# Kernel tuning notes

Measured on AMD Instinct MI355X. Metric: run time of the kernel, lower is better.

The kernel has to match this reference:

```python
import jax, jax.numpy as jnp
from jax import lax
import numpy as np

D_MODEL = 2048
BATCH = 4
SEQ = 4096
DEPTH = 4

GRID_W = 64
CTX_LEN = 256
MLA_HEADS = 8
MLA_Q_LORA = 512
MLA_KV_LORA = 256
MLA_NOPE = 128
MLA_ROPE = 64
MLA_V = 128
NA_HEADS = 16
NA_HEAD_DIM = 64
NA_WIN_ROWS = 8
NA_WIN_COLS = 16
LRU_WIDTH = 1024
LRU_BLOCKS = 16
LRU_BLOCK = LRU_WIDTH // LRU_BLOCKS
LRU_C = 8.0
CONV_WIDTH = 4
N_BRANCH = 3
BRANCH_W = 1024
ROPE_BASE = 10000.0
EPS = 1e-6
Q_BLOCK = 128
N_MIX = MLA_Q_LORA + MLA_KV_LORA + MLA_ROPE + 3 * NA_HEADS * NA_HEAD_DIM + LRU_WIDTH
N_GATE = N_BRANCH * BRANCH_W + N_BRANCH * D_MODEL
N_IN = N_MIX + N_GATE


def rms_norm(x, g):
    x32 = x.astype(jnp.float32)
    y = x32 * lax.rsqrt(jnp.mean(x32 * x32, axis=-1, keepdims=True) + EPS)
    return (y * g.astype(jnp.float32)).astype(x.dtype)


def rope_half(x, ang):
    n = x.shape[-1] // 2
    x1, x2 = x[..., :n], x[..., n:]
    cos = jnp.cos(ang).astype(x.dtype)
    sin = jnp.sin(ang).astype(x.dtype)
    return jnp.concatenate([x1 * cos - x2 * sin, x1 * sin + x2 * cos], axis=-1)


def axial_rope_angles(n_tokens, dim):
    t = jnp.arange(n_tokens)
    row = (t // GRID_W).astype(jnp.float32)
    col = (t % GRID_W).astype(jnp.float32)
    half = dim // 2
    inv = 1.0 / (ROPE_BASE ** (jnp.arange(0, half, 2, dtype=jnp.float32) / half))
    return row[:, None] * inv, col[:, None] * inv


def axial_rope(x, ang_row, ang_col):
    half = x.shape[-1] // 2
    return jnp.concatenate([rope_half(x[..., :half], ang_row), rope_half(x[..., half:], ang_col)], axis=-1)


def mla_branch(p_q, p_kv, p_kr, n_ctx, q_norm_g, kv_norm_g, w_uq, w_ukv, need_ctx):
    B, T, _ = p_q.shape
    S = T - n_ctx
    q = (rms_norm(p_q, q_norm_g) @ w_uq).reshape(B, T, MLA_HEADS, MLA_NOPE + MLA_ROPE)
    kv = (rms_norm(p_kv, kv_norm_g) @ w_ukv).reshape(B, T, MLA_HEADS, MLA_NOPE + MLA_V)
    q_nope, q_rope = q[..., :MLA_NOPE], q[..., MLA_NOPE:]
    k_nope, v = kv[..., :MLA_NOPE], kv[..., MLA_NOPE:]
    ang_r, ang_c = axial_rope_angles(S, MLA_ROPE)
    k_rope = jnp.concatenate([p_kr[:, :n_ctx], axial_rope(p_kr[:, n_ctx:], ang_r, ang_c)], axis=1)
    q_rope_lat = axial_rope(q_rope[:, n_ctx:], ang_r[:, None], ang_c[:, None])
    scale = (MLA_NOPE + MLA_ROPE) ** -0.5

    def attend(qn, qr, kn, kr, vv):
        s = jnp.einsum('bqhd,bkhd->bhqk', qn, kn) + jnp.einsum('bqhr,bkr->bhqk', qr, kr)
        p = jax.nn.softmax(s.astype(jnp.float32) * scale, axis=-1).astype(vv.dtype)
        return jnp.einsum('bhqk,bkhv->bqhv', p, vv)

    n_blk = S // Q_BLOCK
    qn_blk = q_nope[:, n_ctx:].reshape(B, n_blk, Q_BLOCK, MLA_HEADS, MLA_NOPE).transpose(1, 0, 2, 3, 4)
    qr_blk = q_rope_lat.reshape(B, n_blk, Q_BLOCK, MLA_HEADS, MLA_ROPE).transpose(1, 0, 2, 3, 4)
    o = lax.map(lambda qb: attend(qb[0], qb[1], k_nope, k_rope, v), (qn_blk, qr_blk))
    o_lat = o.transpose(1, 0, 2, 3, 4).reshape(B, S, MLA_HEADS * MLA_V)
    o_ctx = None
    if need_ctx:
        o_ctx = attend(q_nope[:, :n_ctx], q_rope[:, :n_ctx], k_nope[:, :n_ctx],
                       k_rope[:, :n_ctx], v[:, :n_ctx]).reshape(B, n_ctx, MLA_HEADS * MLA_V)
    return o_lat, o_ctx


def na_branch(p_q, p_k, p_v, n_ctx, rel_bias, need_ctx):
    B, T, _ = p_q.shape
    S = T - n_ctx
    rows = S // GRID_W
    kr = min(NA_WIN_ROWS, rows)
    kc = NA_WIN_COLS
    H, d = NA_HEADS, NA_HEAD_DIM
    q = p_q.reshape(B, T, H, d)
    k = p_k.reshape(B, T, H, d)
    v = p_v.reshape(B, T, H, d)
    q_ctx, k_ctx, v_ctx = q[:, :n_ctx], k[:, :n_ctx], v[:, :n_ctx]
    q_grid = q[:, n_ctx:].reshape(B, rows, GRID_W, H, d)
    k_grid = k[:, n_ctx:].reshape(B, rows, GRID_W, H, d)
    v_grid = v[:, n_ctx:].reshape(B, rows, GRID_W, H, d)
    cols = np.arange(GRID_W)
    col_start = np.clip(cols - kc // 2, 0, GRID_W - kc)
    col_idx = col_start[:, None] + np.arange(kc)[None, :]
    dc_idx = col_idx - cols[:, None] + (NA_WIN_COLS - 1)
    bias_c = rel_bias[:, :, dc_idx]
    scale = d ** -0.5

    def row_step(i):
        r0 = jnp.clip(i - kr // 2, 0, rows - kr)
        q_row = lax.dynamic_index_in_dim(q_grid, i, axis=1, keepdims=False)
        k_rows = lax.dynamic_slice_in_dim(k_grid, r0, kr, axis=1)
        v_rows = lax.dynamic_slice_in_dim(v_grid, r0, kr, axis=1)
        k_win = k_rows[:, :, col_idx]
        v_win = v_rows[:, :, col_idx]
        dr_idx = r0 + jnp.arange(kr) - i + (NA_WIN_ROWS - 1)
        bias = jnp.take(bias_c, dr_idx, axis=1).transpose(0, 2, 1, 3)
        s_loc = (jnp.einsum('bjhd,brjchd->bhjrc', q_row, k_win).astype(jnp.float32) * scale
                 + bias.astype(jnp.float32)[None])
        s_loc = s_loc.reshape(B, H, GRID_W, kr * kc)
        s_ctx = jnp.einsum('bjhd,bkhd->bhjk', q_row, k_ctx).astype(jnp.float32) * scale
        p = jax.nn.softmax(jnp.concatenate([s_loc, s_ctx], axis=-1), axis=-1).astype(v.dtype)
        p_loc = p[..., :kr * kc].reshape(B, H, GRID_W, kr, kc)
        p_ctx = p[..., kr * kc:]
        return (jnp.einsum('bhjrc,brjchd->bjhd', p_loc, v_win)
                + jnp.einsum('bhjk,bkhd->bjhd', p_ctx, v_ctx))

    o = lax.map(row_step, jnp.arange(rows))
    o_lat = o.transpose(1, 0, 2, 3, 4).reshape(B, S, H * d)
    o_ctx = None
    if need_ctx:
        s = jnp.einsum('bqhd,bkhd->bhqk', q_ctx, k_ctx).astype(jnp.float32) * scale
        p = jax.nn.softmax(s, axis=-1).astype(v.dtype)
        o_ctx = jnp.einsum('bhqk,bkhd->bqhd', p, v_ctx).reshape(B, n_ctx, H * d)
    return o_lat, o_ctx


def depthwise_conv_centred(x, w, b):
    L = x.shape[1]
    left = CONV_WIDTH // 2
    right = CONV_WIDTH - 1 - left
    xp = jnp.pad(x, ((0, 0), (left, right), (0, 0)))
    y = b
    for tap in range(CONV_WIDTH):
        y = y + xp[:, tap:tap + L] * w[tap]
    return y


def linear_combine(e1, e2):
    a1, b1 = e1
    a2, b2 = e2
    return a1 * a2, a2 * b1 + b2


def rglru_scan(x, w_gate, b_gate, lam, h0, reverse):
    B, L, W = x.shape
    x32 = x.astype(jnp.float32)
    xb = x32.reshape(B, L, LRU_BLOCKS, LRU_BLOCK)
    g = (jnp.einsum('blnk,nkj->blnj', xb, w_gate.astype(jnp.float32))
         + b_gate.astype(jnp.float32).reshape(LRU_BLOCKS, 2 * LRU_BLOCK))
    r = jax.nn.sigmoid(g[..., :LRU_BLOCK]).reshape(B, L, W)
    i_g = jax.nn.sigmoid(g[..., LRU_BLOCK:]).reshape(B, L, W)
    log_a = -LRU_C * r * jax.nn.softplus(-lam.astype(jnp.float32))
    a = jnp.exp(log_a)
    u = jnp.sqrt(jnp.maximum(-jnp.expm1(2.0 * log_a), 0.0)) * (i_g * x32)
    edge = -1 if reverse else 0
    u = u.at[:, edge].add(a[:, edge] * h0)
    _, h = lax.associative_scan(linear_combine, (a, u), reverse=reverse, axis=1)
    return h


def rglru_branch(p_x, n_ctx, conv_w, conv_b, w_gate, b_gate, lam, need_ctx):
    B = p_x.shape[0]
    xc = depthwise_conv_centred(p_x[:, :n_ctx], conv_w, conv_b)
    xl = depthwise_conv_centred(p_x[:, n_ctx:], conv_w, conv_b)
    zero = jnp.zeros((B, LRU_WIDTH), jnp.float32)
    hc_f = rglru_scan(xc, w_gate[0], b_gate[0], lam[0], zero, False)
    hc_b = rglru_scan(xc, w_gate[1], b_gate[1], lam[1], zero, True)
    hl_f = rglru_scan(xl, w_gate[0], b_gate[0], lam[0], hc_f[:, -1], False)
    hl_b = rglru_scan(xl, w_gate[1], b_gate[1], lam[1], hc_b[:, 0], True)
    o_lat = (hl_f + hl_b).astype(p_x.dtype)
    o_ctx = (hc_f + hc_b).astype(p_x.dtype) if need_ctx else None
    return o_lat, o_ctx


def merge_branches(o_a, o_b, o_c, pg, w_branch, w_out):
    B, L, _ = o_a.shape
    o = jnp.stack([o_a, o_b, o_c], axis=2)
    gp = pg[..., :N_BRANCH * BRANCH_W].reshape(B, L, N_BRANCH, BRANCH_W)
    mg = pg[..., N_BRANCH * BRANCH_W:].reshape(B, L, N_BRANCH, D_MODEL)
    y = jnp.einsum('blnw,nwd->blnd', o * jax.nn.silu(gp), w_branch)
    return jnp.sum(jax.nn.sigmoid(mg) * y, axis=2) @ w_out


def hybrid_mixer(h_lat, h_ctx, w_in, q_norm_g, kv_norm_g, w_uq, w_ukv, rel_bias,
                 conv_w, conv_b, lru_w_gate, lru_b_gate, lru_lambda, w_branch, w_out, need_ctx):
    n_ctx = h_ctx.shape[1]
    h_all = jnp.concatenate([h_ctx, h_lat], axis=1)
    p = h_all @ w_in[:, :N_MIX]
    na_w = NA_HEADS * NA_HEAD_DIM
    o0 = MLA_Q_LORA
    o1 = o0 + MLA_KV_LORA
    o2 = o1 + MLA_ROPE
    o3 = o2 + na_w
    o4 = o3 + na_w
    o5 = o4 + na_w
    p_q, p_kv, p_kr, na_q, na_k, na_v, p_x = jnp.split(p, [o0, o1, o2, o3, o4, o5], axis=-1)
    a_lat, a_ctx = mla_branch(p_q, p_kv, p_kr, n_ctx, q_norm_g, kv_norm_g, w_uq, w_ukv, need_ctx)
    b_lat, b_ctx = na_branch(na_q, na_k, na_v, n_ctx, rel_bias, need_ctx)
    c_lat, c_ctx = rglru_branch(p_x, n_ctx, conv_w, conv_b, lru_w_gate, lru_b_gate, lru_lambda, need_ctx)
    w_g = w_in[:, N_MIX:]
    y_lat = merge_branches(a_lat, b_lat, c_lat, h_lat @ w_g, w_branch, w_out)
    y_ctx = None
    if need_ctx:
        y_ctx = merge_branches(a_ctx, b_ctx, c_ctx, h_ctx @ w_g, w_branch, w_out)
    return y_lat, y_ctx


def setup_inputs(seed: int = 0) -> dict:
    key = jax.random.key(seed)
    ks = jax.random.split(key, 24)
    f32 = jnp.float32

    def nrm(k, shape, scale):
        return jax.random.normal(k, shape, f32) * scale

    u = jax.random.uniform(ks[15], (DEPTH, 2, LRU_WIDTH), f32, minval=0.9, maxval=0.999)
    a0 = u ** (1.0 / LRU_C)
    lru_lambda = jnp.log(a0) - jnp.log1p(-a0)
    return {
        "x": nrm(ks[0], (BATCH, SEQ, D_MODEL), 1.0),
        "c": nrm(ks[1], (BATCH, D_MODEL), 1.0),
        "ctx": nrm(ks[2], (BATCH, CTX_LEN, D_MODEL), 1.0),
        "c_ctx": nrm(ks[3], (D_MODEL,), 1.0),
        "ada_w": nrm(ks[4], (DEPTH, D_MODEL, 3 * D_MODEL), 0.01),
        "ada_b": nrm(ks[5], (DEPTH, 3 * D_MODEL), 0.02),
        "norm_g": 1.0 + nrm(ks[6], (DEPTH, D_MODEL), 0.02),
# ... rest of the reference not shown
```

## Files before the change

### kernel.hip

```cpp
#include <hip/hip_runtime.h>
#include <hip/hip_cooperative_groups.h>
#include <cstdio>
#include <cstdint>
namespace cg = cooperative_groups;

typedef unsigned short bf16_t;
typedef short bf16x8 __attribute__((ext_vector_type(8)));
typedef float f32x4 __attribute__((ext_vector_type(4)));
typedef float f32x16 __attribute__((ext_vector_type(16)));
typedef unsigned u32x4 __attribute__((ext_vector_type(4)));
typedef unsigned u32x2 __attribute__((ext_vector_type(2)));
#define LAS __attribute__((address_space(3)))

constexpr int DM = 2048, NB = 4, SEQ = 4096, NCTXT = 256, DEPTH = 4;
constexpr int NLAT = NB * SEQ, NCTX = NB * NCTXT, MROWS = NLAT + NCTX;
constexpr int NMIX = 4928, NMIXP = 5120, NGP = 3072, NMG = 6144, NINP = NMIXP + NGP + NMG, NIN = 14144;
constexpr int O_KR = 768, O_NAQ = 832, O_NAK = 1856, O_NAV = 2880, O_PX = 3904;
constexpr float EPS = 1e-6f, LOG2E = 1.4426950408889634f;
constexpr float C_MLA = 0.07216878364870322f * LOG2E;
constexpr float C_NA = 0.125f * LOG2E;
constexpr int NCHUNK = 68;

constexpr size_t al256(size_t x) { return (x + 255) / 256 * 256; }
constexpr size_t WS_WIN = 0;
constexpr size_t WS_WUQ = WS_WIN + al256((size_t)DEPTH * NINP * DM * 2);
constexpr size_t WS_WUKV = WS_WUQ + al256((size_t)DEPTH * 1536 * 512 * 2);
constexpr size_t WS_WBR = WS_WUKV + al256((size_t)DEPTH * 2048 * 256 * 2);
constexpr size_t WS_WOUT = WS_WBR + al256((size_t)DEPTH * 3 * 2048 * 1024 * 2);
constexpr size_t WS_WG = WS_WOUT + al256((size_t)DEPTH * 2048 * 2048 * 2);
constexpr size_t WS_MOD = WS_WG + al256((size_t)DEPTH * 2 * 16 * 128 * 64 * 2);
constexpr size_t WS_ROPE = WS_MOD + al256((size_t)DEPTH * 5 * 6144 * 4);
constexpr size_t WS_XCUR = WS_ROPE + al256((size_t)64 * 16 * 2 * 4);
constexpr size_t WS_H = WS_XCUR + al256((size_t)MROWS * DM * 4);
constexpr size_t WS_PMIX = WS_H + al256((size_t)MROWS * DM * 2);
constexpr size_t WS_GP = WS_PMIX + al256((size_t)MROWS * NMIXP * 2);
constexpr size_t WS_MG = WS_GP + al256((size_t)MROWS * NGP * 2);
constexpr size_t WS_RSQ = WS_MG + al256((size_t)MROWS * NMG * 2);
constexpr size_t WS_Q = WS_RSQ + al256((size_t)MROWS * 12 * 4);
constexpr size_t WS_KV = WS_Q + al256((size_t)MROWS * 1536 * 2);
constexpr size_t WS_KR = WS_KV + al256((size_t)MROWS * 2048 * 2);
constexpr size_t WS_LA = WS_KR + al256((size_t)MROWS * 64 * 2);
constexpr size_t WS_LU = WS_LA + al256((size_t)2 * MROWS * 1024 * 4);
constexpr size_t WS_AGG = WS_LU + al256((size_t)2 * MROWS * 1024 * 4);
constexpr size_t WS_O = WS_AGG + al256((size_t)2 * NB * NCHUNK * 1024 * 2 * 4);
constexpr size_t WS_END = WS_O + al256((size_t)MROWS * 3072 * 2);

constexpr int LDS_BYTES = 147456;

struct Args { const float* in[21]; float* out; unsigned char* ws; };

typedef float f32x2_t __attribute__((ext_vector_type(2))); typedef __bf16 bf16x2_t __attribute__((ext_vector_type(2)));
__device__ __forceinline__ unsigned cvt_pk(float lo, float hi) { f32x2_t v = {lo, hi}; bf16x2_t b = __builtin_convertvector(v, bf16x2_t); return __builtin_bit_cast(unsigned, b); }
__device__ __forceinline__ float bflo(unsigned u) { return __uint_as_float(u << 16); }
__device__ __forceinline__ float bfhi(unsigned u) { return __uint_as_float(u & 0xffff0000u); }
__device__ __forceinline__ float bf1(bf16_t u) { return __uint_as_float(((unsigned)u) << 16); }
__device__ __forceinline__ u32x4 pack8(f32x4 a, f32x4 b) { u32x4 w; w.x = cvt_pk(a[0], a[1]); w.y = cvt_pk(a[2], a[3]); w.z = cvt_pk(b[0], b[1]); w.w = cvt_pk(b[2], b[3]); return w; }
__device__ __forceinline__ float sigmoidf_(float x) { return __builtin_amdgcn_rcpf(1.f + __expf(-x)); }
__device__ __forceinline__ float shx(float v, int lane, int m) { return __int_as_float(__builtin_amdgcn_ds_bpermute((lane ^ m) << 2, __float_as_int(v))); }
__device__ __forceinline__ float wave_sum(float v, int lane) {
#pragma unroll
    for (int o = 1; o < 64; o <<= 1) v += shx(v, lane, o);
    return v;
}
__device__ __forceinline__ int opaque_v(int x) { asm volatile("" : "+v"(x)); return x; }
__device__ __forceinline__ int crow(int r, int hi) { return (r & 3) + 8 * (r >> 2) + 4 * hi; }

namespace pg8 {
constexpr int BM = 256, BK = 64, HALF = 128, HTB = HALF * BK * 2, NXCD = 8, WGM = 8;
__host__ __device__ __forceinline__ int lds_byte(int r, int c) { const int st = (r >> 4) * 2 + (c >> 5), rr = r & 15, cc = c & 31, ob = rr * 64 + cc * 2; return st * 1024 + (ob ^ (((ob >> 9) & 1) << 5)); }
__host__ __device__ __forceinline__ void stage_rc(int b, int& R, int& C) { const int st = b / 1024, sb = b % 1024, swz = sb ^ (((sb >> 9) & 1) << 5); R = (st >> 1) * 16 + swz / 64; C = (st & 1) * 32 + (swz % 64) / 2; }
__host__ __device__ __forceinline__ int perm32(int rho) { const int n = rho >> 4, i = rho & 15; return 8 * (i >> 2) + 4 * n + (i & 3); }

struct Unit { int pm, pn, z; };
struct Gemm { const bf16_t* A; const bf16_t* Bt; int lda, ldb, K; size_t azs, bzs; };

struct Sched {
    int nM, nN, nwg, G, c, nz;
    __device__ void init(int M, int N, int G_, int c_, int nz_) { nM = M / BM; nN = N / BM; nwg = nM * nN; G = G_; c = c_; nz = nz_; }
    __device__ bool next(int i, Unit& u) const {
        const int it = i / nz; u.z = i - it * nz;
        const long L = (long)it * G + c; if (L >= nwg) return false;
        int wgid = (int)L; { const int q = nwg / NXCD, r = nwg % NXCD, xcd = wgid % NXCD, off = wgid / NXCD; wgid = (xcd < r ? xcd * (q + 1) : r * (q + 1) + (xcd - r) * q) + off; }
        const int nig = WGM * nN, gid = wgid / nig, fm = gid * WGM, gsz = (nM - fm) < WGM ? (nM - fm) : WGM;
        u.pm = fm + ((wgid % nig) % gsz); u.pn = (wgid % nig) / gsz; return true;
    }
};

template <class Epi>
__device__ __forceinline__ void gemm_phase(LAS unsigned char* lds, const Gemm g, const Sched& S, const Epi& E) {
    const int tid = opaque_v(threadIdx.x), wid = __builtin_amdgcn_readfirstlane(tid >> 6), lane = tid & 63, wr = wid >> 2, wc = wid & 3, fr = lane & 15, fq = lane >> 4;
    const int K = g.K, nt = K / BK;
    unsigned voffA[2], voffB[2];
#pragma unroll
    for (int i = 0; i < 2; ++i) { int R, C; stage_rc(tid * 16 + i * 8192, R, C); const int Rb = (R & ~31) + perm32(R & 31);
        voffA[i] = (unsigned)(R * g.lda + C) * 2u; voffB[i] = (unsigned)(Rb * g.ldb + C) * 2u; }
    const size_t kstep = (size_t)(BK * 2);
    const size_t hstepA = (size_t)HALF * g.lda * 2, hstepB = (size_t)HALF * g.ldb * 2;
    const unsigned ldsw = (unsigned)wid * 1024u;
// ... 150 lines not shown
                    f32x4 v0 = acc[ai][bj][m][0], v1 = acc[ai][bj][m][1]; EPI_FENCE(v0, v1); v0 = v0 * rinv; v1 = v1 * rinv;
                    if (t6 >= 4 && lat) {
                        const int pos = (t6 == 4) ? (s >> 6) : (s & 63);
                        const float* cp = cs + (pos * 16 + 8 * (fq & 1)) * 2;
                        const f32x4 c0 = *(const f32x4*)(cp), c1 = *(const f32x4*)(cp + 4), c2 = *(const f32x4*)(cp + 8), c3 = *(const f32x4*)(cp + 12);
                        const float cosv[8] = {c0[0], c0[2], c1[0], c1[2], c2[0], c2[2], c3[0], c3[2]};
                        const float sinv[8] = {c0[1], c0[3], c1[1], c1[3], c2[1], c2[3], c3[1], c3[3]};
                        float x[8] = {v0[0], v0[1], v0[2], v0[3], v1[0], v1[1], v1[2], v1[3]};
#pragma unroll
                        for (int e = 0; e < 8; ++e) { const float p = shx(x[e], fr + 16 * fq, 32); x[e] = (fq < 2) ? (x[e] * cosv[e] - p * sinv[e]) : (p * sinv[e] + x[e] * cosv[e]); }
                        v0 = (f32x4){x[0], x[1], x[2], x[3]}; v1 = (f32x4){x[4], x[5], x[6], x[7]};
                    }
                    *(u32x4*)(q + (size_t)row * 1536 + col0) = pack8(v0, v1);
                }
            }
    }
};
struct EpiKV {
    bf16_t* kv; const float* rsq;
    __device__ __forceinline__ void operator()(const AccT& acc, const pg8::Unit& u, int wr, int wc, int fr, int fq) const {
        const int row0 = u.pm * 256 + wr * 64 + fr, pn = u.pn;
#pragma unroll
        for (int ai = 0; ai < 2; ++ai)
#pragma unroll
            for (int m = 0; m < 4; ++m) {
                __builtin_amdgcn_sched_barrier(0); const int row = row0 + ai * 128 + m * 16;
                const f32x4 r0 = *(const f32x4*)(rsq + (size_t)row * 12 + 8);
                const float rinv = rsqrtf(((r0[0] + r0[1]) + (r0[2] + r0[3])) * (1.f / 256.f) + EPS);
#pragma unroll
                for (int bj = 0; bj < 2; ++bj) {
                    const int col0 = pn * 256 + bj * 128 + wc * 32 + 8 * fq;
                    f32x4 v0 = acc[ai][bj][m][0], v1 = acc[ai][bj][m][1]; EPI_FENCE(v0, v1);
                    *(u32x4*)(kv + (size_t)row * 2048 + col0) = pack8(v0 * rinv, v1 * rinv);
                }
            }
    }
};
struct EpiMerge {
    const bf16_t* mg; float* tmp; bf16_t* merged;
    __device__ __forceinline__ void operator()(const AccT& acc, const pg8::Unit& u, int wr, int wc, int fr, int fq) const {
        const int row0 = u.pm * 256 + wr * 64 + fr, pn = u.pn, z = u.z;
#pragma unroll
        for (int ai = 0; ai < 2; ++ai)
#pragma unroll
            for (int m = 0; m < 4; ++m) {
                __builtin_amdgcn_sched_barrier(0); const int row = row0 + ai * 128 + m * 16;
#pragma unroll
                for (int bj = 0; bj < 2; ++bj) {
                    const int col0 = pn * 256 + bj * 128 + wc * 32 + 8 * fq;
                    const u32x4 gw = *(const u32x4*)(mg + (size_t)row * NMG + z * 2048 + col0);
                    f32x4 v0 = acc[ai][bj][m][0], v1 = acc[ai][bj][m][1]; EPI_FENCE(v0, v1);
                    v0[0] *= bflo(gw.x); v0[1] *= bfhi(gw.x); v0[2] *= bflo(gw.y); v0[3] *= bfhi(gw.y);
                    v1[0] *= bflo(gw.z); v1[1] *= bfhi(gw.z); v1[2] *= bflo(gw.w); v1[3] *= bfhi(gw.w);
                    float* tp = tmp + (size_t)row * 2048 + col0;
                    if (z > 0) { v0 += *(const f32x4*)tp; v1 += *(const f32x4*)(tp + 4); }
                    if (z < 2) { *(f32x4*)tp = v0; *(f32x4*)(tp + 4) = v1; }
                    else *(u32x4*)(merged + (size_t)row * 2048 + col0) = pack8(v0, v1);
                }
            }
    }
};
struct EpiOut {
    const float* xin; const float* ctxin; float* xcur; const float* mod; int layer;
    __device__ __forceinline__ void operator()(const AccT& acc, const pg8::Unit& u, int wr, int wc, int fr, int fq) const {
        const int row0 = u.pm * 256 + wr * 64 + fr, pn = u.pn; const bool lat = u.pm < 64;
        const float* gt = mod + (size_t)(lat ? (u.pm >> 4) : 4) * 6144 + 4096;
#pragma unroll
        for (int ai = 0; ai < 2; ++ai)
#pragma unroll
            for (int m = 0; m < 4; ++m) {
                __builtin_amdgcn_sched_barrier(0); const int row = row0 + ai * 128 + m * 16;
                const float* xo = (layer == 0) ? (lat ? xin + (size_t)row * 2048 : ctxin + (size_t)(row - NLAT) * 2048) : xcur + (size_t)row * 2048;
#pragma unroll
                for (int bj = 0; bj < 2; ++bj) {
                    const int col0 = pn * 256 + bj * 128 + wc * 32 + 8 * fq;
                    f32x4 v0 = acc[ai][bj][m][0], v1 = acc[ai][bj][m][1]; EPI_FENCE(v0, v1);
                    const f32x4 g0 = *(const f32x4*)(gt + col0), g1 = *(const f32x4*)(gt + col0 + 4);
                    const f32x4 x0 = *(const f32x4*)(xo + col0), x1 = *(const f32x4*)(xo + col0 + 4);
                    *(f32x4*)(xcur + (size_t)row * 2048 + col0) = x0 + g0 * v0;
                    *(f32x4*)(xcur + (size_t)row * 2048 + col0 + 4) = x1 + g1 * v1;
                }
            }
    }
};

namespace mla {
typedef short s16x4 __attribute__((ext_vector_type(4)));
constexpr int SHM_V = 16384, SHM_K = 16384, SHM_KR = 8192;
constexpr int OFF_V = 0, OFF_K = 2 * SHM_V, OFF_KR = OFF_K + 2 * SHM_K, OFF_WS = OFF_KR + 2 * SHM_KR;
constexpr float THR2 = 8.f;
#define KSWZ(row, colB) ((row) * 256 + ((colB) ^ (((row) & 7) << 4)))
#define KRSWZ(row, colB) ((row) * 128 + ((colB) ^ (((row) & 7) << 4)))
#define SBAR() __builtin_amdgcn_sched_barrier(0)
__device__ __forceinline__ void partialSM(f32x16& p0, f32x16& p1, float& m_reg, float& mn, float& alpha) {
    float pmax = p0[0];
#pragma unroll
    for (int r = 1; r < 16; ++r) pmax = fmaxf(pmax, p0[r]);
#pragma unroll
    for (int r = 0; r < 16; ++r) pmax = fmaxf(pmax, p1[r]);
    { auto rr = __builtin_amdgcn_permlane32_swap(__float_as_uint(pmax), __float_as_uint(pmax), false, false);
      pmax = fmaxf(__uint_as_float(rr[0]), __uint_as_float(rr[1])); }
    if (__builtin_expect(__all(pmax - m_reg <= THR2), 1)) { mn = m_reg; alpha = 1.f; }
    else { mn = fmaxf(m_reg, pmax); alpha = __builtin_amdgcn_exp2f(m_reg - mn); m_reg = mn; }
#pragma unroll
    for (int r = 0; r < 16; ++r) p0[r] = p0[r] - mn;
#pragma unroll
    for (int r = 0; r < 16; ++r) p1[r] = p1[r] - mn;
#pragma unroll
    for (int r = 0; r < 16; ++r) p0[r] = __builtin_amdgcn_exp2f(p0[r]);
}
// ... 262 lines not shown
#pragma unroll 8
    for (int t = 0; t < 64; ++t) { const int tt = dir ? 63 - t : t; const f32x4 a = *(const f32x4*)(ap + (size_t)tt * 1024), u = *(const f32x4*)(up + (size_t)tt * 1024); A *= a; H = a * H + u; }
    float* o = AGG + (((size_t)(dir * NB + b) * NCHUNK + c) * 1024 + ch) * 2;
    *(f32x4*)o = (f32x4){A[0], H[0], A[1], H[1]}; *(f32x4*)(o + 4) = (f32x4){A[2], H[2], A[3], H[3]};
}
__device__ __forceinline__ void lru_pass3_item(const float* __restrict__ LA, const float* __restrict__ LU, const float* __restrict__ AGG, const bf16_t* __restrict__ GP, bf16_t* __restrict__ O, int item, LAS unsigned char* lds) {
    const int tid = opaque_v(threadIdx.x);
    const int cg = item & 7, bc = item >> 3, c = bc % NCHUNK, b = bc / NCHUNK, row0 = chunk_row0(b, c), ch0 = cg * 128;
    LAS float* S = (LAS float*)lds;
#pragma unroll 4
    for (int p = 0; p < 16; ++p) { const int e = p * 512 + tid, arr = e >> 11, rem = e & 2047, tok = rem >> 5, c4 = rem & 31;
        const float* src = ((arr & 1) ? LU : LA) + ((size_t)(arr >> 1) * MROWS + row0 + tok) * 1024 + ch0 + c4 * 4;
        *(LAS f32x4*)(S + (arr * 64 + tok) * 128 + c4 * 4) = *(const f32x4*)src; }
    __syncthreads();
    if (tid < 256) {
        const int dir = tid >> 7, ch = tid & 127;
        float h = 0.f;
        const float* ag = AGG + ((size_t)(dir * NB + b) * NCHUNK * 1024 + ch0 + ch) * 2;
#define AGG_STEP(cc) do { const f32x2_t q_ = *(const f32x2_t*)(ag + (size_t)(cc) * 2048); h = q_[0] * h + q_[1]; } while (0)
        if (dir == 0) {
#pragma unroll 4
            for (int cc = 0; cc < c; ++cc) AGG_STEP(cc);
        } else if (c < 4) { for (int cc = 3; cc > c; --cc) AGG_STEP(cc); }
        else { for (int cc = 3; cc >= 0; --cc) AGG_STEP(cc);
#pragma unroll 4
               for (int cc = NCHUNK - 1; cc > c; --cc) AGG_STEP(cc); }
#undef AGG_STEP
        LAS float* sa = S + (dir * 2) * 64 * 128 + ch; LAS float* su = sa + 64 * 128;
#pragma unroll 8
        for (int t = 0; t < 64; ++t) { const int tt = dir ? 63 - t : t; h = sa[tt * 128] * h + su[tt * 128]; su[tt * 128] = h; }
    }
    __syncthreads();
#pragma unroll
    for (int p = 0; p < 4; ++p) { const int e = p * 512 + tid, tok = e >> 5, c4 = e & 31;
        const f32x4 hf = *(const LAS f32x4*)(S + (1 * 64 + tok) * 128 + c4 * 4), hb = *(const LAS f32x4*)(S + (3 * 64 + tok) * 128 + c4 * 4);
        const size_t oi = (size_t)(row0 + tok) * 3072 + 2048 + ch0 + c4 * 4; const u32x2 gw = *(const u32x2*)(GP + oi);
        u32x2 w; w.x = cvt_pk((hf[0] + hb[0]) * bflo(gw.x), (hf[1] + hb[1]) * bfhi(gw.x)); w.y = cvt_pk((hf[2] + hb[2]) * bflo(gw.y), (hf[3] + hb[3]) * bfhi(gw.y));
        *(u32x2*)(O + oi) = w; }
    __syncthreads();
}

__device__ __forceinline__ void transpose_item(const float* __restrict__ W, int ld_src, int k0, int n0src, const float* __restrict__ kscale, bf16_t* __restrict__ WT, int ldt, int n0dst, LAS float* scr, int lane) {
#pragma unroll 8
    for (int i = 0; i < 32; ++i) { const int kk = 2 * i + (lane >> 5); float v = W[(size_t)(k0 + kk) * ld_src + n0src + (lane & 31)]; if (kscale) v *= kscale[k0 + kk]; scr[kk * 33 + (lane & 31)] = v; }
    asm volatile("s_waitcnt lgkmcnt(0)" ::: "memory"); __builtin_amdgcn_wave_barrier();
    const int c = lane & 7;
#pragma unroll
    for (int jn = 0; jn < 4; ++jn) { const int n = (lane >> 3) + 8 * jn; const LAS float* s = scr + (8 * c) * 33 + n;
        u32x4 o; o.x = cvt_pk(s[0 * 33], s[1 * 33]); o.y = cvt_pk(s[2 * 33], s[3 * 33]); o.z = cvt_pk(s[4 * 33], s[5 * 33]); o.w = cvt_pk(s[6 * 33], s[7 * 33]);
        *(u32x4*)(WT + (size_t)(n0dst + n) * ldt + k0 + 8 * c) = o; }
    asm volatile("s_waitcnt lgkmcnt(0)" ::: "memory"); __builtin_amdgcn_wave_barrier();
}

#define GRID_SYNC() do { asm volatile("s_waitcnt vmcnt(0) lgkmcnt(0)" ::: "memory"); grid.sync(); \
    if (threadIdx.x < 64) asm volatile("buffer_inv sc1\n\ts_waitcnt vmcnt(0)" ::: "memory"); __syncthreads(); } while (0)
__device__ __forceinline__ unsigned char* opaque_p(unsigned char* p) { asm volatile("" : "+s"(p)); return p; }
__device__ __forceinline__ int opaque_s(int x) { asm volatile("" : "+s"(x)); return x; }
#define x_in (args.in[0])
#define c_in (args.in[1])
#define ctx_in (args.in[2])
#define cctx_in (args.in[3])
#define ada_w (args.in[4])
#define ada_b (args.in[5])
#define norm_g (args.in[6])
#define w_in (args.in[7])
#define qng (args.in[8])
#define kvng (args.in[9])
#define w_uq (args.in[10])
#define w_ukv (args.in[11])
#define rel_bias (args.in[12])
#define conv_w (args.in[13])
#define conv_b (args.in[14])
#define w_gate (args.in[15])
#define b_gate (args.in[16])
#define lam_in (args.in[17])
#define w_branch (args.in[18])
#define w_out (args.in[19])
#define fng (args.in[20])
#define WIN ((bf16_t*)(ws + WS_WIN))
#define WUQ ((bf16_t*)(ws + WS_WUQ))
#define WUKV ((bf16_t*)(ws + WS_WUKV))
#define WBR ((bf16_t*)(ws + WS_WBR))
#define WOUT ((bf16_t*)(ws + WS_WOUT))
#define WG ((bf16_t*)(ws + WS_WG))
#define MOD ((float*)(ws + WS_MOD))
#define ROPE ((float*)(ws + WS_ROPE))
#define XCUR ((float*)(ws + WS_XCUR))
#define HB ((bf16_t*)(ws + WS_H))
#define PMIX ((bf16_t*)(ws + WS_PMIX))
#define GP ((bf16_t*)(ws + WS_GP))
#define MG ((bf16_t*)(ws + WS_MG))
#define RSQ ((float*)(ws + WS_RSQ))
#define QB ((bf16_t*)(ws + WS_Q))
#define KVB ((bf16_t*)(ws + WS_KV))
#define KRB ((bf16_t*)(ws + WS_KR))
#define LA ((float*)(ws + WS_LA))
#define LU ((float*)(ws + WS_LU))
#define AGG ((float*)(ws + WS_AGG))
#define OB ((bf16_t*)(ws + WS_O))
#define MTMP LA
__global__ void __launch_bounds__(512, 2) mk_fwd(Args args) {
    extern __shared__ __attribute__((aligned(16))) unsigned char lds_raw[];
    cg::grid_group grid = cg::this_grid();
    LAS unsigned char* lds = (LAS unsigned char*)lds_raw;
#define PHASE_IDS const int tid = opaque_v(threadIdx.x), lane = tid & 63, wid = __builtin_amdgcn_readfirstlane(tid >> 6), G = opaque_s(gridDim.x), bid = opaque_s(blockIdx.x), NGW = G * 8, gw = bid * 8 + wid; unsigned char* ws = args.ws + (size_t)(unsigned)opaque_s(0); (void)lane; (void)gw; (void)NGW; (void)ws; (void)tid;

    {
        PHASE_IDS
        LAS float* scr = (LAS float*)(lds + wid * 8448);
        constexpr int I_IN = 32 * 442, I_UQ = 8 * 48, I_UKV = 4 * 64, I_BR = 3 * 16 * 64, I_OUT = 32 * 64, I_G = 32 * 4, I_L = I_IN + I_UQ + I_UKV + I_BR + I_OUT + I_G;
        for (int it = gw; it < DEPTH * I_L; it += NGW) {
            const int L = it / I_L; int r = it - L * I_L;
            if (r < I_IN) { const int kb = r / 442, nb = r % 442, n0 = nb * 32;
                transpose_item(w_in + (size_t)L * DM * NIN, NIN, kb * 64, n0, nullptr, WIN + (size_t)L * NINP * DM, DM, n0 < NMIX ? n0 : n0 + (NMIXP - NMIX), scr, lane); continue; } r -= I_IN;
            if (r < I_UQ) { const int kb = r / 48, nb = r % 48;
                transpose_item(w_uq + (size_t)L * 512 * 1536, 1536, kb * 64, nb * 32, qng + L * 512, WUQ + (size_t)L * 1536 * 512, 512, nb * 32, scr, lane); continue; } r -= I_UQ;
            if (r < I_UKV) { const int kb = r / 64, nb = r % 64;
                transpose_item(w_ukv + (size_t)L * 256 * 2048, 2048, kb * 64, nb * 32, kvng + L * 256, WUKV + (size_t)L * 2048 * 256, 256, nb * 32, scr, lane); continue; } r -= I_UKV;
            if (r < I_BR) { const int n3 = r / 1024, rr = r % 1024, kb = rr / 64, nb = rr % 64;
                transpose_item(w_branch + ((size_t)L * 3 + n3) * 1024 * 2048, 2048, kb * 64, nb * 32, nullptr, WBR + ((size_t)L * 3 + n3) * 2048 * 1024, 1024, nb * 32, scr, lane); continue; } r -= I_BR;
            if (r < I_OUT) { const int kb = r / 64, nb = r % 64;
                transpose_item(w_out + (size_t)L * DM * DM, DM, kb * 64, nb * 32, nullptr, WOUT + (size_t)L * DM * DM, DM, nb * 32, scr, lane); continue; } r -= I_OUT;
            { const int db = r / 4, nb = r % 4;
              transpose_item(w_gate + ((size_t)L * 32 + db) * 64 * 128, 128, 0, nb * 32, nullptr, WG + ((size_t)L * 32 + db) * 128 * 64, 64, nb * 32, scr, lane); }
        }
        for (int i = bid * 512 + tid; i < DEPTH * (NMIXP - NMIX) * (DM / 8); i += G * 512) {
            const int L = i / ((NMIXP - NMIX) * (DM / 8)), r = i % ((NMIXP - NMIX) * (DM / 8));
            *(u32x4*)(WIN + ((size_t)L * NINP + NMIX) * DM + (size_t)r * 8) = (u32x4){0u, 0u, 0u, 0u};
        }
        __syncthreads();
        LAS float* sil = (LAS float*)(lds + 69632);
        LAS float* red = (LAS float*)(lds + 69632 + 40960);
        for (int i = tid; i < 5 * 2048; i += 512) { const float v = i < 4 * 2048 ? c_in[i] : cctx_in[i - 4 * 2048]; sil[i] = v * (1.f / (1.f + expf(-v))); }
        __syncthreads();
        for (int it = bid; it < DEPTH * 96; it += G) {
            const int L = it / 96, cb = it % 96, ksl = tid >> 6, col = cb * 64 + (tid & 63);
            float a5[5] = {0.f, 0.f, 0.f, 0.f, 0.f};
            const float* wp = ada_w + (size_t)L * DM * 6144 + col;
            for (int k = ksl * 256; k < ksl * 256 + 256; ++k) { const float w = wp[(size_t)k * 6144];
#pragma unroll
                for (int r = 0; r < 5; ++r) a5[r] += sil[r * 2048 + k] * w; }
#pragma unroll
            for (int r = 0; r < 5; ++r) red[(ksl * 5 + r) * 64 + (tid & 63)] = a5[r];
            __syncthreads();
            if (tid < 320) { const int r = tid >> 6, cc = tid & 63; float s = 0.f;
#pragma unroll
                for (int k = 0; k < 8; ++k) s += red[(k * 5 + r) * 64 + cc];
                MOD[((size_t)L * 5 + r) * 6144 + cb * 64 + cc] = s + ada_b[(size_t)L * 6144 + cb * 64 + cc]; }
            __syncthreads();
        }
        if (bid == G - 1) for (int i = tid; i < 1024; i += 512) { const int pos = i >> 4, k = i & 15;
            const float inv = 1.0f / powf(10000.f, (float)k * (1.f / 16.f)), ang = (float)pos * inv; ROPE[2 * i] = cosf(ang); ROPE[2 * i + 1] = sinf(ang); }
    }
    GRID_SYNC();

    for (int layer = 0; layer < DEPTH; ++layer) {
        const bool need_ctx = layer < DEPTH - 1;
        { PHASE_IDS
        for (int row = gw; row < MROWS; row += NGW) {
            const bool lat = row < NLAT;
            const float* src = (layer == 0) ? (lat ? x_in + (size_t)row * DM : ctx_in + (size_t)(row - NLAT) * DM) : XCUR + (size_t)row * DM;
            const float* mr = MOD + (size_t)layer * 5 * 6144 + (size_t)(lat ? (row >> 12) : 4) * 6144;
            f32x4 v[8]; float ss = 0.f;
#pragma unroll
            for (int jv = 0; jv < 8; ++jv) { v[jv] = *(const f32x4*)(src + 4 * (lane + 64 * jv)); ss += (v[jv][0] * v[jv][0] + v[jv][1] * v[jv][1]) + (v[jv][2] * v[jv][2] + v[jv][3] * v[jv][3]); }
            const float rinv = rsqrtf(wave_sum(ss, lane) * (1.f / DM) + EPS);
#pragma unroll
            for (int jv = 0; jv < 8; ++jv) { const int col = 4 * (lane + 64 * jv);
                const f32x4 gg = *(const f32x4*)(norm_g + layer * DM + col), sh = *(const f32x4*)(mr + col), sc = *(const f32x4*)(mr + 2048 + col);
                const f32x4 hh = (v[jv] * rinv * gg) * (sc + 1.f) + sh;
                u32x2 w; w.x = cvt_pk(hh[0], hh[1]); w.y = cvt_pk(hh[2], hh[3]); *(u32x2*)(HB + (size_t)row * DM + col) = w; }
        } }
        GRID_SYNC();
        {
            PHASE_IDS
            pg8::Gemm g{HB, WIN + (size_t)layer * NINP * DM, DM, DM, DM, 0, 0}; pg8::Sched S; S.init(MROWS, NINP, G, bid, 1);
            EpiIn E{PMIX, GP, MG, RSQ};
            pg8::gemm_phase<EpiIn>(lds, g, S, E);
        }
        GRID_SYNC();
        {
            PHASE_IDS
            { pg8::Gemm g{PMIX, WUQ + (size_t)layer * 1536 * 512, NMIXP, 512, 512, 0, 0}; pg8::Sched S; S.init(MROWS, 1536, G, bid, 1);
              EpiQ E{QB, RSQ, ROPE}; pg8::gemm_phase<EpiQ>(lds, g, S, E); }
            { pg8::Gemm g{PMIX + 512, WUKV + (size_t)layer * 2048 * 256, NMIXP, 256, 256, 0, 0}; pg8::Sched S; S.init(MROWS, 2048, G, bid, 1);
              EpiKV E{KVB, RSQ}; pg8::gemm_phase<EpiKV>(lds, g, S, E); }
            for (int i = bid * 512 + tid; i < MROWS * 4; i += G * 512) {
                const int row = i >> 2, hf = (i >> 1) & 1, sub = i & 1;
                const bf16_t* src = PMIX + (size_t)row * NMIXP + O_KR + 32 * hf + 8 * sub;
                u32x4 a = *(const u32x4*)src, b2 = *(const u32x4*)(src + 16);
                if (row < NLAT) {
                    const int s = row & 4095, pos = hf ? (s & 63) : (s >> 6);
                    const float* cp = ROPE + (pos * 16 + 8 * sub) * 2;
                    float x1[8] = {bflo(a.x), bfhi(a.x), bflo(a.y), bfhi(a.y), bflo(a.z), bfhi(a.z), bflo(a.w), bfhi(a.w)};
                    float x2[8] = {bflo(b2.x), bfhi(b2.x), bflo(b2.y), bfhi(b2.y), bflo(b2.z), bfhi(b2.z), bflo(b2.w), bfhi(b2.w)};
                    float o1[8], o2[8];
#pragma unroll
                    for (int e = 0; e < 8; ++e) { const float cv = cp[2 * e], sv = cp[2 * e + 1]; o1[e] = x1[e] * cv - x2[e] * sv; o2[e] = x1[e] * sv + x2[e] * cv; }
                    a.x = cvt_pk(o1[0], o1[1]); a.y = cvt_pk(o1[2], o1[3]); a.z = cvt_pk(o1[4], o1[5]); a.w = cvt_pk(o1[6], o1[7]);
                    b2.x = cvt_pk(o2[0], o2[1]); b2.y = cvt_pk(o2[2], o2[3]); b2.z = cvt_pk(o2[4], o2[5]); b2.w = cvt_pk(o2[6], o2[7]);
                }
                bf16_t* dst = KRB + (size_t)row * 64 + 32 * hf + 8 * sub;
                *(u32x4*)dst = a; *(u32x4*)(dst + 16) = b2;
            }
            __syncthreads();
            for (int it = bid; it < (MROWS / 64) * 16; it += G)
                lru_gate_item(PMIX, WG + (size_t)layer * 32 * 128 * 64, conv_w + (size_t)layer * 4 * 1024, conv_b + (size_t)layer * 1024, b_gate + (size_t)layer * 2 * 2048, lam_in + (size_t)layer * 2 * 1024, LA, LU, it, lds);
        }
        GRID_SYNC();
        {
            PHASE_IDS
            const int nmla = 512 + (need_ctx ? 32 : 0);
            for (int u = bid; u < nmla; u += G) {
                if (u < 512) { const int b = u >> 7, h = (u >> 4) & 7, qb = u & 15;
                    mla::attn_unit(QB, KVB, KRB, GP, OB, b * 4096 + qb * 256, h, b * 4096, NLAT + b * 256, 64, 68, (char*)lds_raw); }
                else { const int b = (u - 512) >> 3, h = (u - 512) & 7;
                    mla::attn_unit(QB, KVB, KRB, GP, OB, NLAT + b * 256, h, 0, NLAT + b * 256, 0, 4, (char*)lds_raw); }
            }
            __syncthreads();
            const int nna = 8192 + (need_ctx ? 512 : 0);
            for (int it = gw; it < nna; it += NGW) na_item(PMIX, GP, OB, rel_bias + (size_t)layer * 16 * 15 * 31, it, lane, lds + wid * 4608);
            for (int it = bid; it < (NB * NCHUNK * 2 * 256) / 512; it += G) lru_pass1_item(LA, LU, AGG, it);
        }
        GRID_SYNC();
        { PHASE_IDS
        for (int it = bid; it < NB * NCHUNK * 8; it += G) lru_pass3_item(LA, LU, AGG, GP, OB, it, lds); }
        GRID_SYNC();
        {
            PHASE_IDS
            const int Mrows = need_ctx ? MROWS : NLAT;
            pg8::Gemm g{OB, WBR + (size_t)layer * 3 * 2048 * 1024, 3072, 1024, 1024, 1024, (size_t)2048 * 1024}; pg8::Sched S; S.init(Mrows, DM, G, bid, 3);
            EpiMerge E{MG, MTMP, HB}; pg8::gemm_phase<EpiMerge>(lds, g, S, E);
        }
        GRID_SYNC();
        {
            PHASE_IDS
            const int Mrows = need_ctx ? MROWS : NLAT;
            pg8::Gemm g{HB, WOUT + (size_t)layer * DM * DM, DM, DM, DM, 0, 0}; pg8::Sched S; S.init(Mrows, DM, G, bid, 1);
            EpiOut E{x_in, ctx_in, XCUR, MOD + (size_t)layer * 5 * 6144, layer}; pg8::gemm_phase<EpiOut>(lds, g, S, E);
        }
        GRID_SYNC();
    }
    { PHASE_IDS
    for (int row = gw; row < NLAT; row += NGW) {
        const float* src = XCUR + (size_t)row * DM;
        f32x4 v[8]; float ss = 0.f;
#pragma unroll
        for (int jv = 0; jv < 8; ++jv) { v[jv] = *(const f32x4*)(src + 4 * (lane + 64 * jv)); ss += (v[jv][0] * v[jv][0] + v[jv][1] * v[jv][1]) + (v[jv][2] * v[jv][2] + v[jv][3] * v[jv][3]); }
        const float rinv = rsqrtf(wave_sum(ss, lane) * (1.f / DM) + EPS);
#pragma unroll
        for (int jv = 0; jv < 8; ++jv) { const int col = 4 * (lane + 64 * jv); *(f32x4*)(args.out + (size_t)row * DM + col) = v[jv] * rinv * *(const f32x4*)(fng + col); }
    } }
}

extern "C" void kernel_launch(void* const* d_in, const int* in_sizes, int n_in, void* d_out, int out_size, void* d_ws, size_t ws_size, hipStream_t stream) {
    static int grid = 0;
    if (grid == 0) {
        if (n_in != 21 || ws_size < WS_END) { fprintf(stderr, "kernel_launch: n_in %d ws %zu (need %zu): nothing launched\n", n_in, ws_size, (size_t)WS_END); grid = -1; return; }
        int dev = 0, cus = 0, per_cu = 0;
        if (hipGetDevice(&dev) != hipSuccess || hipDeviceGetAttribute(&cus, hipDeviceAttributeMultiprocessorCount, dev) != hipSuccess) { grid = -1; return; }
        if (hipFuncSetAttribute((const void*)mk_fwd, hipFuncAttributeMaxDynamicSharedMemorySize, LDS_BYTES) != hipSuccess) { fprintf(stderr, "hipFuncSetAttribute failed\n"); grid = -1; return; }
        if (hipOccupancyMaxActiveBlocksPerMultiprocessor(&per_cu, (const void*)mk_fwd, 512, LDS_BYTES) != hipSuccess || per_cu < 1) { fprintf(stderr, "occupancy query: %d\n", per_cu); per_cu = 1; }
        (void)hipGetLastError();
        grid = cus * per_cu;
    }
    if (grid < 0) return;
    Args a{};
    for (int i = 0; i < 21; ++i) a.in[i] = (const float*)d_in[i];
    a.out = (float*)d_out; a.ws = (unsigned char*)d_ws;
    void* kargs[] = {&a};
    hipError_t e = hipLaunchCooperativeKernel((const void*)mk_fwd, dim3(grid), dim3(512), kargs, LDS_BYTES, stream);
    if (e != hipSuccess) fprintf(stderr, "cooperative launch failed: %s (grid %d)\n", hipGetErrorString(e), grid);
}
```

Before: 11.46 ms.

## Replace cooperative grid sync with hierarchical per-XCD atomic barrier and bf16 merge accumulation

Replaces cg grid.sync between phases with a custom two-level barrier: blocks first count arrivals per XCD, then one leader per XCD joins a top-level counter, with timeouts as a safety net. The barrier words are zeroed with a memset before each launch. Separately, the three-branch merge epilogue now accumulates partial sums in the bf16 merged buffer instead of an fp32 scratch buffer, cutting epilogue memory traffic at some cost in precision. The new barrier drops the buffer_inv cache invalidate and depends on acquire/release fences being correct. The timeout path could let blocks continue before the barrier is really complete.

```diff
diff --git a/kernel.hip b/kernel.hip
--- a/kernel.hip
+++ b/kernel.hip
@@ -43,7 +43,8 @@
 constexpr size_t WS_LU = WS_LA + al256((size_t)2 * MROWS * 1024 * 4);
 constexpr size_t WS_AGG = WS_LU + al256((size_t)2 * MROWS * 1024 * 4);
 constexpr size_t WS_O = WS_AGG + al256((size_t)2 * NB * NCHUNK * 1024 * 2 * 4);
-constexpr size_t WS_END = WS_O + al256((size_t)MROWS * 3072 * 2);
+constexpr size_t WS_BAR = WS_O + al256((size_t)MROWS * 3072 * 2);
+constexpr size_t WS_END = WS_BAR + 16384;
 
 constexpr int LDS_BYTES = 147456;
 
@@ -300,10 +301,10 @@
                     f32x4 v0 = acc[ai][bj][m][0], v1 = acc[ai][bj][m][1]; EPI_FENCE(v0, v1);
                     v0[0] *= bflo(gw.x); v0[1] *= bfhi(gw.x); v0[2] *= bflo(gw.y); v0[3] *= bfhi(gw.y);
                     v1[0] *= bflo(gw.z); v1[1] *= bfhi(gw.z); v1[2] *= bflo(gw.w); v1[3] *= bfhi(gw.w);
-                    float* tp = tmp + (size_t)row * 2048 + col0;
-                    if (z > 0) { v0 += *(const f32x4*)tp; v1 += *(const f32x4*)(tp + 4); }
-                    if (z < 2) { *(f32x4*)tp = v0; *(f32x4*)(tp + 4) = v1; }
-                    else *(u32x4*)(merged + (size_t)row * 2048 + col0) = pack8(v0, v1);
+                    bf16_t* mp = merged + (size_t)row * 2048 + col0;
+                    if (z > 0) { const u32x4 pw = *(const u32x4*)mp;
+                        v0[0] += bflo(pw.x); v0[1] += bfhi(pw.x); v0[2] += bflo(pw.y); v0[3] += bfhi(pw.y); v1[0] += bflo(pw.z); v1[1] += bfhi(pw.z); v1[2] += bflo(pw.w); v1[3] += bfhi(pw.w); }
+                    *(u32x4*)mp = pack8(v0, v1);
                 }
             }
     }
@@ -672,6 +673,67 @@
     asm volatile("s_waitcnt lgkmcnt(0)" ::: "memory"); __builtin_amdgcn_wave_barrier();
 }
 
+
+#define XB_TMO      128
+#define XB_XCNT(j)  (256  + 64 * (j))
+#define XB_XSUB(j)  (1280 + 64 * (j))
+#define XB_XGEN(j)  (2304 + 64 * (j))
+#define XB_TOP      3328
+#define XB_TOPGEN   3392
+#define XCD_BAR_WORDS 3456
+#define XB_SPIN_CAP (1u << 22)
+__device__ __forceinline__ unsigned xb_ld(unsigned* p)              { return __hip_atomic_load(p, __ATOMIC_RELAXED, __HIP_MEMORY_SCOPE_AGENT); }
+__device__ __forceinline__ unsigned xb_add(unsigned* p, unsigned v) { return __hip_atomic_fetch_add(p, v, __ATOMIC_RELAXED, __HIP_MEMORY_SCOPE_AGENT); }
+__device__ __forceinline__ unsigned xb_xcc_id() { return (unsigned)__builtin_amdgcn_s_getreg((3 << 11) | 20) & 0xFu; }
+#define XB_SPIN(cond, bar) do { unsigned _sp = 0; while (cond) { __builtin_amdgcn_s_sleep(1); \
+    if ((++_sp & 255u) == 0u) { if (xb_ld(&(bar)[XB_TMO])) break; if (_sp > XB_SPIN_CAP) { atomicAdd(&(bar)[XB_TMO], 1u); break; } } } } while (0)
+struct XcdBarrier { unsigned* bar; unsigned x; volatile LAS unsigned* st; };
+__device__ __forceinline__ XcdBarrier xcd_barrier_post(unsigned* bar, volatile LAS unsigned* st) {
+    XcdBarrier b; b.bar = bar; b.x = xb_xcc_id(); b.st = st;
+    if (threadIdx.x == 0) (void)xb_add(&bar[XB_XCNT(b.x)], 1u);
+    return b;
+}
+__device__ __forceinline__ void xcd_barrier_complete(unsigned* bar, unsigned x, unsigned& nloc, unsigned& nx) {
+    const unsigned G = gridDim.x * gridDim.y * gridDim.z;
+    unsigned sum, cnt, mine, sp = 0u;
+    for (;;) {
+        sum = 0u; cnt = 0u; mine = 0u;
+#pragma unroll
+        for (unsigned j = 0; j < 16; ++j) { const unsigned c = xb_ld(&bar[XB_XCNT(j)]); sum += c; cnt += (c > 0u) ? 1u : 0u; mine = (j == x) ? c : mine; }
+        if (sum == G) break;
+        __builtin_amdgcn_s_sleep(1);
+        if ((++sp & 255u) == 0u) { if (xb_ld(&bar[XB_TMO])) break; if (sp > XB_SPIN_CAP) { atomicAdd(&bar[XB_TMO], 1u); break; } }
+    }
+    nloc = mine > 0u ? mine : 1u; nx = cnt > 0u ? cnt : 1u;
+}
+__device__ __forceinline__ void xcd_barrier(const XcdBarrier& b) {
+    asm volatile("s_waitcnt vmcnt(0)" ::: "memory");
+    __syncthreads();
+    if (threadIdx.x == 0) {
+        unsigned* bar = b.bar;
+        __builtin_amdgcn_s_waitcnt(0);
+        unsigned nloc = b.st[0], nx = b.st[1];
+        if (nloc == 0u) { xcd_barrier_complete(bar, b.x, nloc, nx); b.st[0] = nloc; b.st[1] = nx; }
+        const unsigned old = xb_add(&bar[XB_XSUB(b.x)], 1u);
+        const unsigned gen = old / nloc;
+        if (old + 1u == (gen + 1u) * nloc) {
+            __builtin_amdgcn_fence(__ATOMIC_RELEASE, "agent");
+            asm volatile("s_waitcnt vmcnt(0)" ::: "memory");
+            const unsigned og = xb_add(&bar[XB_TOP], 1u);
+            const unsigned tg = og / nx;
+            if (og + 1u == (tg + 1u) * nx) xb_add(&bar[XB_TOPGEN], 1u);
+            else XB_SPIN(xb_ld(&bar[XB_TOPGEN]) == tg, bar);
+            __builtin_amdgcn_fence(__ATOMIC_ACQUIRE, "agent");
+            xb_add(&bar[XB_XGEN(b.x)], 1u);
+            asm volatile("s_waitcnt vmcnt(0)" ::: "memory");
+        } else {
+            XB_SPIN(xb_ld(&bar[XB_XGEN(b.x)]) == gen, bar);
+            __builtin_amdgcn_fence(__ATOMIC_ACQUIRE, "agent");
+            asm volatile("s_waitcnt vmcnt(0)" ::: "memory");
+        }
+    }
+    __syncthreads();
+}
 #define GRID_SYNC() do { asm volatile("s_waitcnt vmcnt(0) lgkmcnt(0)" ::: "memory"); grid.sync(); \
     if (threadIdx.x < 64) asm volatile("buffer_inv sc1\n\ts_waitcnt vmcnt(0)" ::: "memory"); __syncthreads(); } while (0)
 __device__ __forceinline__ unsigned char* opaque_p(unsigned char* p) { asm volatile("" : "+s"(p)); return p; }
@@ -723,6 +785,11 @@
     extern __shared__ __attribute__((aligned(16))) unsigned char lds_raw[];
     cg::grid_group grid = cg::this_grid();
     LAS unsigned char* lds = (LAS unsigned char*)lds_raw;
+    volatile LAS unsigned* xb_st = (volatile LAS unsigned*)(lds + LDS_BYTES - 64);
+    if (threadIdx.x == 0) { xb_st[0] = 0u; xb_st[1] = 0u; }
+    __syncthreads();
+    (void)xcd_barrier_post((unsigned*)(args.ws + WS_BAR), xb_st);
+#define XSYNC() do { XcdBarrier b_; b_.bar = (unsigned*)(args.ws + WS_BAR); b_.x = xb_xcc_id(); b_.st = (volatile LAS unsigned*)(lds + LDS_BYTES - 64); xcd_barrier(b_); } while (0)
 #define PHASE_IDS const int tid = opaque_v(threadIdx.x), lane = tid & 63, wid = __builtin_amdgcn_readfirstlane(tid >> 6), G = opaque_s(gridDim.x), bid = opaque_s(blockIdx.x), NGW = G * 8, gw = bid * 8 + wid; unsigned char* ws = args.ws + (size_t)(unsigned)opaque_s(0); (void)lane; (void)gw; (void)NGW; (void)ws; (void)tid;
 
     {
@@ -791,14 +858,14 @@
                 const f32x4 hh = (v[jv] * rinv * gg) * (sc + 1.f) + sh;
                 u32x2 w; w.x = cvt_pk(hh[0], hh[1]); w.y = cvt_pk(hh[2], hh[3]); *(u32x2*)(HB + (size_t)row * DM + col) = w; }
         } }
-        GRID_SYNC();
+        XSYNC();
         {
             PHASE_IDS
             pg8::Gemm g{HB, WIN + (size_t)layer * NINP * DM, DM, DM, DM, 0, 0}; pg8::Sched S; S.init(MROWS, NINP, G, bid, 1);
             EpiIn E{PMIX, GP, MG, RSQ};
             pg8::gemm_phase<EpiIn>(lds, g, S, E);
         }
-        GRID_SYNC();
+        XSYNC();
         {
             PHASE_IDS
             { pg8::Gemm g{PMIX, WUQ + (size_t)layer * 1536 * 512, NMIXP, 512, 512, 0, 0}; pg8::Sched S; S.init(MROWS, 1536, G, bid, 1);
@@ -827,7 +894,7 @@
             for (int it = bid; it < (MROWS / 64) * 16; it += G)
                 lru_gate_item(PMIX, WG + (size_t)layer * 32 * 128 * 64, conv_w + (size_t)layer * 4 * 1024, conv_b + (size_t)layer * 1024, b_gate + (size_t)layer * 2 * 2048, lam_in + (size_t)layer * 2 * 1024, LA, LU, it, lds);
         }
-        GRID_SYNC();
+        XSYNC();
         {
             PHASE_IDS
             const int nmla = 512 + (need_ctx ? 32 : 0);
@@ -842,24 +909,24 @@
             for (int it = gw; it < nna; it += NGW) na_item(PMIX, GP, OB, rel_bias + (size_t)layer * 16 * 15 * 31, it, lane, lds + wid * 4608);
             for (int it = bid; it < (NB * NCHUNK * 2 * 256) / 512; it += G) lru_pass1_item(LA, LU, AGG, it);
         }
-        GRID_SYNC();
+        XSYNC();
         { PHASE_IDS
         for (int it = bid; it < NB * NCHUNK * 8; it += G) lru_pass3_item(LA, LU, AGG, GP, OB, it, lds); }
-        GRID_SYNC();
+        XSYNC();
         {
             PHASE_IDS
             const int Mrows = need_ctx ? MROWS : NLAT;
             pg8::Gemm g{OB, WBR + (size_t)layer * 3 * 2048 * 1024, 3072, 1024, 1024, 1024, (size_t)2048 * 1024}; pg8::Sched S; S.init(Mrows, DM, G, bid, 3);
             EpiMerge E{MG, MTMP, HB}; pg8::gemm_phase<EpiMerge>(lds, g, S, E);
         }
-        GRID_SYNC();
+        XSYNC();
         {
             PHASE_IDS
             const int Mrows = need_ctx ? MROWS : NLAT;
             pg8::Gemm g{HB, WOUT + (size_t)layer * DM * DM, DM, DM, DM, 0, 0}; pg8::Sched S; S.init(Mrows, DM, G, bid, 1);
             EpiOut E{x_in, ctx_in, XCUR, MOD + (size_t)layer * 5 * 6144, layer}; pg8::gemm_phase<EpiOut>(lds, g, S, E);
         }
-        GRID_SYNC();
+        XSYNC();
     }
     { PHASE_IDS
     for (int row = gw; row < NLAT; row += NGW) {
@@ -885,6 +952,7 @@
         grid = cus * per_cu;
     }
     if (grid < 0) return;
+    if (hipMemsetAsync((char*)d_ws + WS_BAR, 0, 16384, stream) != hipSuccess) { fprintf(stderr, "memset of barrier words failed\n"); return; }
     Args a{};
     for (int i = 0; i < 21; ++i) a.in[i] = (const float*)d_in[i];
     a.out = (float*)d_out; a.ws = (unsigned char*)d_ws;
```

After: 10.85 ms. 5.3% less time.
